# Kernel tuning notes

Hardware: AMD Instinct MI355X
Metric: run time of the kernel (lower is better)

## Reference

```python
"""Hybrid bidirectional encoder trunk: DEPTH layers of parallel head groups (Hymba-style).

Each layer: adaLN-modulated RMSNorm -> one combined input projection whose columns are
partitioned between a Fourier-mixing group (FNet-style 2-D DFT, real part, per-group linear
map) and a bidirectional gated linear attention group (GLA, chunked, low-rank data-dependent
decay, one scan per direction). Each branch is multiplied by its own SiLU gate path, the
branch outputs are concatenated and sent through one output projection, and the result is
added to the residual stream through an adaLN gate. A final RMSNorm closes the trunk.

Inputs:  x (BATCH, SEQ, D_MODEL) float32, c (BATCH, D_MODEL) float32, per-layer weights
         stacked on a leading DEPTH axis.
Output:  (BATCH, SEQ, D_MODEL)
"""
import jax, jax.numpy as jnp
from jax import lax

D_MODEL = 1024
BATCH = 8
SEQ = 2048
DEPTH = 4

EXPAND = 2
D_MIX = EXPAND * D_MODEL
D_FOURIER = D_MIX // 2
D_GLA = D_MIX - D_FOURIER
N_FOURIER_GROUPS = 4
FOURIER_GROUP = D_FOURIER // N_FOURIER_GROUPS
N_GLA_HEADS = 4
D_GLA_KEY = D_GLA // 2
GLA_HEAD_K = D_GLA_KEY // N_GLA_HEADS
GLA_HEAD_V = D_GLA // N_GLA_HEADS
GATE_RANK = 16
GATE_LOGIT_NORMALIZER = 16.0
CHUNK = 64
EPS = 1e-6
SPLIT_SIZES = (D_FOURIER, D_FOURIER, D_GLA_KEY, D_GLA_KEY, D_GLA, D_GLA, GATE_RANK, GATE_RANK)
D_IN_PROJ = D_FOURIER * 2 + D_GLA_KEY * 2 + D_GLA * 2 + GATE_RANK * 2


def _split_points():
    pts, acc = [], 0
    for s in SPLIT_SIZES[:-1]:
        acc += s
        pts.append(acc)
    return pts


def rmsnorm(x, g):
    xf = x.astype(jnp.float32)
    y = xf * lax.rsqrt(jnp.mean(xf * xf, axis=-1, keepdims=True) + EPS) * g.astype(jnp.float32)
    return y.astype(x.dtype)


def fourier_mix(u, w_map):
    b, l, _ = u.shape
    ug = u.reshape(b, l, N_FOURIER_GROUPS, FOURIER_GROUP).astype(jnp.float32)
    spec = jnp.fft.fft2(ug, axes=(1, 3), norm="ortho").real
    y = jnp.einsum("blgc,gcd->blgd", spec, w_map.astype(jnp.float32))
    return y.reshape(b, l, D_FOURIER).astype(u.dtype)


def gla_direction(q, k, v, log_a, strict):
    """Chunked gated linear attention, one direction.
    q, k, log_a: (B, H, L, dk); v: (B, H, L, dv); all float32.
    o_t = sum_{s<=t (or s<t if strict)} (q_t * exp(b_t - b_s)) . k_s  v_s, b = cumsum(log_a)."""
    b, h, l, dk = q.shape
    dv = v.shape[-1]
    n = l // CHUNK

    def chunks(t):
        return t.reshape(b, h, n, CHUNK, t.shape[-1])

    q, k, v, log_a = chunks(q), chunks(k), chunks(v), chunks(log_a)
    cum = jnp.cumsum(log_a, axis=3)
    ref = cum[:, :, :, CHUNK // 2:CHUNK // 2 + 1]
    last = cum[:, :, :, -1:]
    qi = q * jnp.exp(cum - ref)
    ki = k * jnp.exp(ref - cum)
    scores = jnp.einsum("bhncd,bhnsd->bhncs", qi, ki)
    mask = jnp.tril(jnp.ones((CHUNK, CHUNK), dtype=bool), k=-1 if strict else 0)
    scores = jnp.where(mask, scores, 0.0)
    o_intra = jnp.einsum("bhncs,bhnsv->bhncv", scores, v)
    q_dec = q * jnp.exp(cum)
    k_dec = k * jnp.exp(last - cum)
    chunk_decay = jnp.exp(last[:, :, :, 0, :])

    def step(state, inp):
        qd, kd, vc, dec = inp
        o = jnp.einsum("bhcd,bhdv->bhcv", qd, state)
        state = dec[..., None] * state + jnp.einsum("bhcd,bhcv->bhdv", kd, vc)
        return state, o

    xs = (jnp.moveaxis(q_dec, 2, 0), jnp.moveaxis(k_dec, 2, 0),
          jnp.moveaxis(v, 2, 0), jnp.moveaxis(chunk_decay, 2, 0))
    s0 = jnp.zeros((b, h, dk, dv), jnp.float32)
    _, o_inter = lax.scan(step, s0, xs)
    o_inter = jnp.moveaxis(o_inter, 0, 2)
    return (o_intra + o_inter).reshape(b, h, l, dv)


def gla_mix(q, k, v, gf_low, gb_low, w_af, b_af, w_ab, b_ab, norm_g):
    b, l, _ = q.shape

    def heads(t, d):
        return t.astype(jnp.float32).reshape(b, l, N_GLA_HEADS, d).transpose(0, 2, 1, 3)

    qh = heads(q, GLA_HEAD_K) * (GLA_HEAD_K ** -0.5)
    kh = heads(k, GLA_HEAD_K)
    vh = heads(v, GLA_HEAD_V)
    log_af = jax.nn.log_sigmoid(gf_low.astype(jnp.float32) @ w_af.astype(jnp.float32)
                                + b_af.astype(jnp.float32)) / GATE_LOGIT_NORMALIZER
    log_ab = jax.nn.log_sigmoid(gb_low.astype(jnp.float32) @ w_ab.astype(jnp.float32)
                                + b_ab.astype(jnp.float32)) / GATE_LOGIT_NORMALIZER
    o_fwd = gla_direction(qh, kh, vh, heads(log_af, GLA_HEAD_K), strict=False)
    flip = lambda t: jnp.flip(t, axis=2)
    o_bwd = flip(gla_direction(flip(qh), flip(kh), flip(vh),
                               flip(heads(log_ab, GLA_HEAD_K)), strict=True))
    o = o_fwd + o_bwd
    o = o * lax.rsqrt(jnp.mean(o * o, axis=-1, keepdims=True) + EPS)
    o = o.transpose(0, 2, 1, 3).reshape(b, l, D_GLA) * norm_g.astype(jnp.float32)
    return o.astype(q.dtype)


def setup_inputs(seed: int = 0) -> dict:
    key = jax.random.key(seed)
    ks = jax.random.split(key, 16)
    f32 = jnp.float32
    nrm = lambda k, shape, s: jax.random.normal(k, shape, f32) * s
    return {
        "x": nrm(ks[0], (BATCH, SEQ, D_MODEL), 1.0),
        "c": nrm(ks[1], (BATCH, D_MODEL), 1.0),
        "norm_g": 1.0 + nrm(ks[2], (DEPTH, D_MODEL), 0.02),
        "w_ada": nrm(ks[3], (DEPTH, D_MODEL, 3 * D_MODEL), D_MODEL ** -0.5),
        "b_ada": nrm(ks[4], (DEPTH, 3 * D_MODEL), 0.02),
        "w_in": nrm(ks[5], (DEPTH, D_MODEL, D_IN_PROJ), D_MODEL ** -0.5),
        "w_fmap": nrm(ks[6], (DEPTH, N_FOURIER_GROUPS, FOURIER_GROUP, FOURIER_GROUP), FOURIER_GROUP ** -0.5),
        "w_af": nrm(ks[7], (DEPTH, GATE_RANK, D_GLA_KEY), GATE_RANK ** -0.5),
        "b_af": nrm(ks[8], (DEPTH, D_GLA_KEY), 0.1),
        "w_ab": nrm(ks[9], (DEPTH, GATE_RANK, D_GLA_KEY), GATE_RANK ** -0.5),
        "b_ab": nrm(ks[10], (DEPTH, D_GLA_KEY), 0.1),
        "gla_norm_g": 1.0 + nrm(ks[11], (DEPTH, D_GLA), 0.02),
        "w_out": nrm(ks[12], (DEPTH, D_MIX, D_MODEL), D_MIX ** -0.5),
        "final_g": 1.0 + nrm(ks[13], (D_MODEL,), 0.02),
    }


def reference(x, c, norm_g, w_ada, b_ada, w_in, w_fmap, w_af, b_af, w_ab, b_ab,
              gla_norm_g, w_out, final_g):
    pts = _split_points()
    c_act = jax.nn.silu(c)
    for layer in range(DEPTH):
        mod = c_act @ w_ada[layer] + b_ada[layer]
        shift, scale, gate = jnp.split(mod, 3, axis=-1)
        h = rmsnorm(x, norm_g[layer]) * (1.0 + scale[:, None, :]) + shift[:, None, :]
        proj = h @ w_in[layer]
        u_f, z_f, q, k, v, r, gf_low, gb_low = jnp.split(proj, pts, axis=-1)
        y_f = fourier_mix(u_f, w_fmap[layer]) * jax.nn.silu(z_f)
        y_g = gla_mix(q, k, v, gf_low, gb_low, w_af[layer], b_af[layer],
                      w_ab[layer], b_ab[layer], gla_norm_g[layer]) * jax.nn.silu(r)
        y = jnp.concatenate([y_f, y_g], axis=-1) @ w_out[layer]
        x = x + gate[:, None, :] * y
    return rmsnorm(x, final_g)
```

## Files before the change

### kernel.hip

```cpp
#include <hip/hip_runtime.h>
#include <cstdio>
#include <cstdint>

#ifndef MK_PER_PHASE
#define MK_PER_PHASE 0
#endif

namespace pg8 {
#define PG8_LAS __attribute__((address_space(3)))
typedef unsigned short bf16_t;
typedef short bf16x8 __attribute__((ext_vector_type(8)));
typedef float f32x4 __attribute__((ext_vector_type(4)));
typedef unsigned u32x4 __attribute__((ext_vector_type(4)));
typedef unsigned u32x2 __attribute__((ext_vector_type(2)));
constexpr int BM = 256, BK = 64, HALF = 128, HTB = HALF * BK * 2  , STAGE_BYTES = 8 * HTB, NXCD = 8, WGM = 8;

__host__ __device__ __forceinline__ int lds_byte(int r, int c) { const int st = (r >> 4) * 2 + (c >> 5), rr = r & 15, cc = c & 31, ob = rr * 64 + cc * 2; return st * 1024 + (ob ^ (((ob >> 9) & 1) << 5)); }
__host__ __device__ __forceinline__ void stage_rc(int b, int& R, int& C) { const int st = b / 1024, sb = b % 1024, swz = sb ^ (((sb >> 9) & 1) << 5); R = (st >> 1) * 16 + swz / 64; C = (st & 1) * 32 + (swz % 64) / 2; }
__host__ __device__ __forceinline__ int perm32(int rho) { const int n = rho >> 4, i = rho & 15; return 8 * (i >> 2) + 4 * n + (i & 3); }

struct Unit { int pm, pn, bz; unsigned aoff, boff, coff; };
struct Gemm { const bf16_t* A; const bf16_t* A2; const bf16_t* Bt; int K, lda, ldb, ksplit; };

struct StaticOrder {
    int nM, nN, nwg, G, c;
    __host__ __device__ void init(int M, int N, int G_, int c_) { nM = M / BM; nN = N / BM; nwg = nM * nN; G = G_; c = c_; }
    __host__ __device__ bool next(int i, Unit& u) const {
        const long L = (long)i * G + c; if (L >= nwg) return false;
        int wgid = (int)L; { const int q = nwg / NXCD, r = nwg % NXCD, xcd = wgid % NXCD, off = wgid / NXCD; wgid = (xcd < r ? xcd * (q + 1) : r * (q + 1) + (xcd - r) * q) + off; }
        const int nig = WGM * nN, gid = wgid / nig, fm = gid * WGM, gsz = (nM - fm) < WGM ? (nM - fm) : WGM;
        u.pm = fm + ((wgid % nig) % gsz); u.pn = (wgid % nig) / gsz; u.bz = 0; u.aoff = 0u; u.boff = 0u; u.coff = 0u; return true;
    }
};
struct BatchOrder {
    int nM, nN, G, c;
    __host__ __device__ void init(int M, int N, int G_, int c_) { nM = M / BM; nN = N / BM; G = G_; c = c_; }
    __host__ __device__ bool next(int i, Unit& u) const {
        const int per = nM * nN; const long L = (long)i * G + c; if (L >= 8L * per) return false;
        const int bz = (int)(L % 8), t = (int)(L / 8); u.bz = bz; u.pm = t / nN; u.pn = t % nN; u.aoff = 0u; u.boff = (unsigned)bz * (1024u * 4096u * 2u); u.coff = 0u; return true;
    }
};

struct WcOrder {
    int G, c;
    __host__ __device__ bool next(int i, Unit& u) const { const int L = i * G + c; if (L >= 32) return false;
        u.pm = 0; u.pn = 0; u.bz = L; u.aoff = (unsigned)(L >> 1) * 131072u; u.boff = (unsigned)(L & 1) * 131072u; u.coff = (unsigned)L * 65536u; return true; }
};
struct FoldOrder {
    int G, c;
    __host__ __device__ bool next(int i, Unit& u) const { const int L = i * G + c; if (L >= 128) return false;
        const int z = L >> 2, part = z & 1, g = (z >> 1) & 3, l = z >> 3;
        u.pm = 0; u.pn = L & 3; u.bz = z; u.aoff = (unsigned)z * 131072u; u.boff = (unsigned)(l * 1048576 + g * 256) * 2u; u.coff = (unsigned)((l * 6144 + part * 1024 + g * 256) * 1024); return true; }
};

typedef float f32x2_t __attribute__((ext_vector_type(2)));
typedef __bf16 b16x2_t __attribute__((ext_vector_type(2)));
__device__ __forceinline__ unsigned cvt_pk_bf16(float lo, float hi) { const f32x2_t v = {lo, hi}; return __builtin_bit_cast(unsigned, __builtin_convertvector(v, b16x2_t)); }

template <class Epi, class Sched, bool ALIGN_EPI>
__device__ __forceinline__ void gemm_phase(PG8_LAS unsigned char* lds, const int tid, const Gemm g, const Sched& S, const Epi& E) {
    const int wid = __builtin_amdgcn_readfirstlane(tid >> 6), lane = tid & 63, wr = wid >> 2, wc = wid & 3, fr = lane & 15, fq = lane >> 4;
    const int K = g.K, nt = K / BK, ks = g.ksplit;
    unsigned voffA[2], voffB[2];
#pragma unroll
    for (int i = 0; i < 2; ++i) { int R, C; stage_rc(tid * 16 + i * 8192, R, C); const int Rb = Epi::PERM ? ((R & ~31) + perm32(R & 31)) : R;
        voffA[i] = (unsigned)(R * g.lda + C) * 2u; voffB[i] = (unsigned)(Rb * g.ldb + C) * 2u; }
    const size_t kstep = (size_t)(BK * 2);
    const size_t hstepA = (size_t)HALF * g.lda * 2, tstepA = 2 * hstepA, hstepB = (size_t)HALF * g.ldb * 2, tstepB = 2 * hstepB;
    const unsigned ldsw = (unsigned)wid * 1024u;
    const int aoff = lds_byte(wr * 64 + fr, fq * 8), boff = lds_byte(wc * 32 + fr, fq * 8);
#define PG8_SA(b, h) (((b) * 2 + (h)) * HTB)
#define PG8_SB(b, h) ((4 + (b) * 2 + (h)) * HTB)
#define PG8_STAGE(bufoff, gbase, voff) do { _Pragma("unroll") for (int _i = 0; _i < 2; ++_i) \
        __builtin_amdgcn_global_load_lds((const unsigned*)((const char*)(gbase) + (voff)[_i]), (PG8_LAS unsigned*)(lds + (bufoff) + ldsw + _i * 8192), 16, 0, 0); } while (0)
#define PG8_LDA(dst, b, h) do { _Pragma("unroll") for (int m = 0; m < 4; ++m) _Pragma("unroll") for (int k = 0; k < 2; ++k) dst[m][k] = *(const PG8_LAS bf16x8*)(lds + PG8_SA(b, h) + aoff + m * 2048 + k * 1024); } while (0)
#define PG8_LDB(dst, b, h) do { _Pragma("unroll") for (int n = 0; n < 2; ++n) _Pragma("unroll") for (int k = 0; k < 2; ++k) dst[n][k] = *(const PG8_LAS bf16x8*)(lds + PG8_SB(b, h) + boff + n * 2048 + k * 1024); } while (0)
#define PG8_MMA(ai, bj, At, Bt) do { __builtin_amdgcn_s_setprio(1); _Pragma("unroll") for (int m = 0; m < 4; ++m) _Pragma("unroll") for (int n = 0; n < 2; ++n) _Pragma("unroll") for (int k = 0; k < 2; ++k) \
        acc[ai][bj][m][n] = __builtin_amdgcn_mfma_f32_16x16x32_bf16(Bt[n][k], At[m][k], acc[ai][bj][m][n], 0, 0, 0); __builtin_amdgcn_s_setprio(0); } while (0)
#define PG8_WAIT_V(n) asm volatile("s_waitcnt vmcnt(" #n ")" ::: "memory")
#define PG8_WAIT_L(n) asm volatile("s_waitcnt lgkmcnt(" #n ")" ::: "memory")
#define PG8_BAR __builtin_amdgcn_s_barrier()
#define PG8_SCHED __builtin_amdgcn_sched_barrier(0)
#define PG8_APT(b1, t) ((b1) + (long long)(t) * (long long)kstep + ((t) >= ks ? d2 : 0ll))
    Unit cur, nxt; int ui = 0;
    if (!S.next(0, cur)) return;
    f32x4 acc[2][2][4][2];
#pragma unroll
    for (int a = 0; a < 2; ++a)
#pragma unroll
        for (int b = 0; b < 2; ++b)
#pragma unroll
            for (int m = 0; m < 4; ++m)
#pragma unroll
                for (int n = 0; n < 2; ++n) acc[a][b][m][n] = (f32x4){0.f, 0.f, 0.f, 0.f};
    bf16x8 At[4][2], B0[2][2], B1[2][2];
// ... 227 lines not shown
            for (int n = 0; n < 2; ++n) bv[bj][n] = *(const pg8::f32x4*)(sw + (size_t)b * NSW + 2048 + pn * 256 + col0 + bj * 128 + 4 * n);
#pragma unroll
        for (int ai = 0; ai < 2; ++ai)
#pragma unroll
            for (int m = 0; m < 4; ++m) {
                const int row = u.pm * 256 + ai * 128 + wr * 64 + m * 16 + fr;
                const pg8::f32x4 p = *(const pg8::f32x4*)(ssq + (size_t)row * 4);
                const float rs = rsqrtf(((p[0] + p[1]) + (p[2] + p[3])) * (1.f / 1024.f) + EPS);
                bf16* rowp = dst + (size_t)row * ldc + dcol + col0;
#pragma unroll
                for (int bj = 0; bj < 2; ++bj) {
                    pg8::f32x4 v0 = acc[ai][bj][m][0] * rs + bv[bj][0], v1 = acc[ai][bj][m][1] * rs + bv[bj][1];
                    if (mode == 1) {
#pragma unroll
                        for (int j = 0; j < 4; ++j) { v0[j] = silu_f(v0[j]); v1[j] = silu_f(v1[j]); }
                    } else if (mode == 2) { v0 = v0 * 0.08838834764831845f; v1 = v1 * 0.08838834764831845f; }
                    pg8::u32x4 w; w.x = pg8::cvt_pk_bf16(v0[0], v0[1]); w.y = pg8::cvt_pk_bf16(v0[2], v0[3]); w.z = pg8::cvt_pk_bf16(v1[0], v1[1]); w.w = pg8::cvt_pk_bf16(v1[2], v1[3]);
                    *(pg8::u32x4*)(rowp + bj * 128) = w;
                }
            }
    }
};
struct EpiAB {
    static constexpr bool PERM = true, AFTER_DRAIN = false;
    const float* ssq; const float* sw; bf16* abT;
    __device__ __forceinline__ void operator()(const pg8::f32x4 (&acc)[2][2][4][2], const pg8::Unit& u, int wr, int wc, int fr, int fq) const {
        const int b = u.pn >> 3, pos0 = (u.pn & 7) * 256 + wc * 32 + 8 * fq, tok0 = u.pn * 256 + wc * 32 + 8 * fq;
        pg8::f32x4 rs[2][2];
#pragma unroll
        for (int bj = 0; bj < 2; ++bj)
#pragma unroll
            for (int n = 0; n < 2; ++n)
#pragma unroll
                for (int j = 0; j < 4; ++j) {
                    const pg8::f32x4 p = *(const pg8::f32x4*)(ssq + (size_t)(tok0 + bj * 128 + 4 * n + j) * 4);
                    rs[bj][n][j] = rsqrtf(((p[0] + p[1]) + (p[2] + p[3])) * (1.f / 1024.f) + EPS);
                }
#pragma unroll
        for (int ai = 0; ai < 2; ++ai)
#pragma unroll
            for (int m = 0; m < 4; ++m) {
                const int np = u.pm * 256 + ai * 128 + wr * 64 + m * 16 + fr;
                const float bias = sw[(size_t)b * NSW + np];
                bf16* rowp = abT + ((size_t)(b * 1024 + (np & 1023)) * 4096 + (size_t)(np >> 10) * 2048 + pos0);
#pragma unroll
                for (int bj = 0; bj < 2; ++bj) {
                    const pg8::f32x4 v0 = acc[ai][bj][m][0] * rs[bj][0] + bias, v1 = acc[ai][bj][m][1] * rs[bj][1] + bias;
                    pg8::u32x4 w; w.x = pg8::cvt_pk_bf16(v0[0], v0[1]); w.y = pg8::cvt_pk_bf16(v0[2], v0[3]); w.z = pg8::cvt_pk_bf16(v1[0], v1[1]); w.w = pg8::cvt_pk_bf16(v1[2], v1[3]);
                    *(pg8::u32x4*)(rowp + bj * 128) = w;
                }
            }
    }
};
struct EpiDft {
    static constexpr bool PERM = true, AFTER_DRAIN = false;
    bf16* zf;
    __device__ __forceinline__ void operator()(const pg8::f32x4 (&acc)[2][2][4][2], const pg8::Unit& u, int wr, int wc, int fr, int fq) const {
        const int col0 = u.pn * 256 + wc * 32 + 8 * fq;
#pragma unroll
        for (int ai = 0; ai < 2; ++ai)
#pragma unroll
            for (int m = 0; m < 4; ++m) {
                const int tok = u.bz * 2048 + u.pm * 256 + ai * 128 + wr * 64 + m * 16 + fr;
                bf16* rowp = zf + (size_t)tok * 1024 + col0;
#pragma unroll
                for (int bj = 0; bj < 2; ++bj) {
                    const pg8::u32x4 z = *(const pg8::u32x4*)(rowp + bj * 128);
                    const pg8::f32x4 a0 = acc[ai][bj][m][0], a1 = acc[ai][bj][m][1];
                    pg8::u32x4 w;
                    w.x = pg8::cvt_pk_bf16(a0[0] * bflo(z.x), a0[1] * bfhi(z.x)); w.y = pg8::cvt_pk_bf16(a0[2] * bflo(z.y), a0[3] * bfhi(z.y));
                    w.z = pg8::cvt_pk_bf16(a1[0] * bflo(z.z), a1[1] * bfhi(z.z)); w.w = pg8::cvt_pk_bf16(a1[2] * bflo(z.w), a1[3] * bfhi(z.w));
                    *(pg8::u32x4*)(rowp + bj * 128) = w;
                }
            }
    }
};
struct EpiOut {
    static constexpr bool PERM = false, AFTER_DRAIN = true;
    const float* xin; float* xout; bf16* xg; float* ssq; const float* gate; const float* gmodn;
    __device__ __forceinline__ void fused(pg8::f32x4 (&acc)[2][2][4][2], const pg8::Unit& u, int wr, int wc, int fr, int fq, PG8_LAS unsigned char* lds, int wid, int lane) const {
        const int b = u.pm >> 3, col0 = u.pn * 256 + wc * 32 + 4 * fq;
        PG8_LAS float* P = (PG8_LAS float*)lds;
        pg8::f32x4 gt[2][2], gm[2][2];
#pragma unroll
        for (int bj = 0; bj < 2; ++bj)
#pragma unroll
            for (int n = 0; n < 2; ++n) {
                gt[bj][n] = *(const pg8::f32x4*)(gate + (size_t)b * 3072 + col0 + bj * 128 + n * 16);
                gm[bj][n] = gmodn ? *(const pg8::f32x4*)(gmodn + (size_t)b * 1024 + col0 + bj * 128 + n * 16) : (pg8::f32x4){0.f, 0.f, 0.f, 0.f};
            }
#pragma unroll
        for (int ai = 0; ai < 2; ++ai)
#pragma unroll
            for (int m = 0; m < 4; ++m) {
                const int rl = ai * 128 + wr * 64 + m * 16 + fr; const size_t off = (size_t)(u.pm * 256 + rl) * 1024 + col0;
                float s = 0.f;
#pragma unroll
                for (int bj = 0; bj < 2; ++bj)
#pragma unroll
                    for (int n = 0; n < 2; ++n) {
                        const pg8::f32x4 xv = *(const pg8::f32x4*)(xin + off + bj * 128 + n * 16);
                        const pg8::f32x4 o = xv + gt[bj][n] * acc[ai][bj][m][n];
                        *(pg8::f32x4*)(xout + off + bj * 128 + n * 16) = o;
                        s += (o[0] * o[0] + o[1] * o[1]) + (o[2] * o[2] + o[3] * o[3]);
                        if (gmodn) { const pg8::f32x4 h = o * gm[bj][n]; pg8::u32x2 w; w.x = pg8::cvt_pk_bf16(h[0], h[1]); w.y = pg8::cvt_pk_bf16(h[2], h[3]); *(pg8::u32x2*)(xg + off + bj * 128 + n * 16) = w; }
                    }
// ... 137 lines not shown
        smallm_item(F, F_w_in + (size_t)l * 1024 * DIN, DIN, ch * 64, DIN, nullptr, swraw + (size_t)l * 8 * DIN, DIN, sv, red); }
    __syncthreads();
}

__device__ __forceinline__ void phase_p2(const Frame& F) {
    const bf16* wct = (const bf16*)(F.ws + WS_WCT);
    const float* swraw = (const float*)(F.ws + WS_SWRAW); float* sw = (float*)(F.ws + WS_SW);
    const int gw = F.vcu * NWAVES + F.wave, NGW = F.G * NWAVES;
    for (int it = gw; it < 4 * 2048; it += NGW) { const int l = it >> 11, np = it & 2047, part = np >> 10, g = (np >> 8) & 3, d = np & 255, z = (l * 4 + g) * 2 + part;
        const v2u w4 = *(const v2u*)(wct + ((size_t)z * 256 + d) * 256 + 4 * F.lane);
        const float w0 = bflo(w4.x), w1 = bfhi(w4.x), w2 = bflo(w4.y), w3 = bfhi(w4.y);
        float mine = 0.f;
#pragma unroll
        for (int b = 0; b < 8; ++b) { const f32x4 su = *(const f32x4*)(swraw + (size_t)(l * 8 + b) * DIN + g * 256 + 4 * F.lane); float sacc = su[0] * w0 + su[1] * w1 + su[2] * w2 + su[3] * w3;
#pragma unroll
            for (int o = 1; o < 64; o <<= 1) sacc += __shfl_xor(sacc, o);
            mine = (F.lane == b) ? sacc : mine; }
        if (F.lane < 8) sw[(size_t)(l * 8 + F.lane) * NSW + np] = mine; }
    const int gt = F.vcu * NTHR + F.tid, NGT = F.G * NTHR;
    for (int e = gt; e < 4 * 8 * (NSW - 2048); e += NGT) { const int r = e % (NSW - 2048), lb = e / (NSW - 2048), np = 2048 + r;
        sw[(size_t)lb * NSW + np] = (np < NPJ) ? swraw[(size_t)lb * DIN + np - 1024] : swraw[(size_t)lb * DIN + 5120 + (np - NPJ)]; }
}

__device__ __forceinline__ void gate_rows(const Frame& F, int l) {
    const bf16* xg = (const bf16*)(F.ws + WS_XG); const bf16* wtg = (const bf16*)(F.ws + WS_WTG) + (size_t)l * 32 * 1024;
    const float* ssq = (const float*)(F.ws + WS_SSQ); const float* sw = (const float*)(F.ws + WS_SW) + (size_t)l * 8 * NSW; float* glow = (float*)(F.ws + WS_GLOW);
    const int mt = F.wave >> 1, nt = F.wave & 1, fr = F.lane & 15, fq = F.lane >> 4;
    for (int it = F.vcu; it < MTOK / 64; it += F.G) {
        const int row0 = it * 64 + 16 * mt;
        const bf16* ap = xg + (size_t)(row0 + fr) * 1024 + 8 * fq; const bf16* bp = wtg + (size_t)(16 * nt + fr) * 1024 + 8 * fq;
        pg8::f32x4 acc = {0.f, 0.f, 0.f, 0.f};
#pragma unroll 8
        for (int ks = 0; ks < 32; ++ks) { const pg8::bf16x8 a = *(const pg8::bf16x8*)(ap + 32 * ks), b = *(const pg8::bf16x8*)(bp + 32 * ks);
            acc = __builtin_amdgcn_mfma_f32_16x16x32_bf16(a, b, acc, 0, 0, 0); }
        const float bias = sw[(size_t)(row0 >> 11) * NSW + NPJ + 16 * nt + fr];
#pragma unroll
        for (int r = 0; r < 4; ++r) { const int row = row0 + 4 * fq + r; const f32x4 p = *(const f32x4*)(ssq + (size_t)row * 4); const float rs = rsqrtf(((p[0] + p[1]) + (p[2] + p[3])) * (1.f / 1024.f) + EPS);
            glow[(size_t)row * 32 + 16 * nt + fr] = acc[r] * rs + bias; }
    }
}

__host__ __device__ __forceinline__ unsigned off_b(unsigned row, unsigned ch) { return 256u * row + 16u * (ch ^ (((row & 3) << 2) | ((row >> 2) & 3))); }
__host__ __device__ __forceinline__ unsigned off_v(unsigned row, unsigned ch) { return 1024u * (row >> 3) + 512u * (ch >> 2) + 64u * (row & 7) + 16u * ((ch & 3) ^ ((row >> 2) & 3)); }
__device__ __forceinline__ void fourier_ct(const Frame& F) {
    typedef float f32x16 __attribute__((ext_vector_type(16)));
    typedef float f32x8 __attribute__((ext_vector_type(8)));
    typedef short s16x8 __attribute__((ext_vector_type(8)));
    typedef short s16x4 __attribute__((ext_vector_type(4)));
    typedef __bf16 b16x8 __attribute__((ext_vector_type(8)));
    const bf16* abT = (const bf16*)(F.ws + WS_AB); bf16* zf = (bf16*)(F.ws + WS_ZF);
    LAS unsigned char* M2L = F.lds + 131072; LAS unsigned char* TWL = F.lds + 147456;
    const int lane = F.lane, hh = lane >> 5, blk = (lane >> 4) & 1, q4 = (lane & 15) >> 2, p4 = lane & 3;
    for (int e = F.tid; e < 1536; e += NTHR) *(LAS v4u*)(M2L + e * 16) = *(const v4u*)(F.ws + WS_TM2 + (size_t)e * 16);
    s16x8 m1[2][4];
#pragma unroll
    for (int ri = 0; ri < 2; ++ri)
#pragma unroll
        for (int s4 = 0; s4 < 4; ++s4) m1[ri][s4] = *(const s16x8*)(F.ws + WS_TM1 + (size_t)(((ri * 4 + s4) * 64 + lane) * 16));
    __syncthreads();
    for (int it = F.vcu; it < 256; it += F.G) {
        const int b = it >> 5, cb = it & 31;
        const bf16* colbase = abT + (size_t)(b * 1024 + cb * 32 + 4 * F.wave) * 4096;
        LAS unsigned char* slot0 = F.lds + F.wave * 16384;
        unsigned soff[8];
#pragma unroll
        for (int i = 0; i < 8; ++i) { const int p = i >> 2, rowlo = (lane >> 2) & 7, l1 = 8 * (i & 3) + rowlo, ch = 4 * (lane >> 5) + ((lane & 3) ^ ((((i & 3) & 1) << 1) | (rowlo >> 2))); soff[i] = (unsigned)(p * 2048 + l1 * 64 + ch * 8); }
#define CT_ISSUE(j, buf) do { _Pragma("unroll") for (int i_ = 0; i_ < 8; ++i_) \
        __builtin_amdgcn_global_load_lds((const unsigned*)(colbase + (size_t)(j) * 4096 + soff[i_]), (LAS unsigned*)(slot0 + (buf) * 8192 + i_ * 1024), 16, 0, 0); } while (0)
        CT_ISSUE(0, 0); CT_ISSUE(1, 1);
        unsigned outp[2][2][16];
        float hold[2][16];
#pragma unroll
        for (int j = 0; j < 4; ++j) {
            if (j < 3) asm volatile("s_waitcnt vmcnt(8)" ::: "memory"); else asm volatile("s_waitcnt vmcnt(0)" ::: "memory");
            LAS unsigned char* slot = slot0 + (j & 1) * 8192;
            f32x16 acc[2][2];
#pragma unroll
            for (int mt = 0; mt < 2; ++mt)
#pragma unroll
                for (int ri = 0; ri < 2; ++ri)
#pragma unroll
                    for (int r = 0; r < 16; ++r) acc[mt][ri][r] = 0.f;
#pragma unroll
            for (int s4 = 0; s4 < 4; ++s4)
#pragma unroll
                for (int mt = 0; mt < 2; ++mt) {
                    LAS unsigned char* tb = slot + (s4 >> 1) * 4096;
                    const int r0 = 16 * (s4 & 1) + 8 * hh + q4, chn = 4 * mt + 2 * blk + (p4 >> 1);
                    const s16x4 lo = __builtin_amdgcn_ds_read_tr16_b64_v4i16((LAS s16x4*)(tb + off_v(r0, chn) + 8 * (p4 & 1))), hi = __builtin_amdgcn_ds_read_tr16_b64_v4i16((LAS s16x4*)(tb + off_v(r0 + 4, chn) + 8 * (p4 & 1)));
                    const s16x8 a = __builtin_shufflevector(lo, hi, 0, 1, 2, 3, 4, 5, 6, 7);
                    acc[mt][0] = __builtin_amdgcn_mfma_f32_32x32x16_bf16(a, m1[0][s4], acc[mt][0], 0, 0, 0);
                    acc[mt][1] = __builtin_amdgcn_mfma_f32_32x32x16_bf16(a, m1[1][s4], acc[mt][1], 0, 0, 0);
                }
            asm volatile("" ::: "memory");
            if (j + 2 < 4) CT_ISSUE(j + 2, j & 1);
            s16x8 yp[2][2][2];
#pragma unroll
            for (int mt = 0; mt < 2; ++mt) {
                f32x16 yr, yi;
#pragma unroll
                for (int g = 0; g < 4; ++g) { const v4u t4 = *(const LAS v4u*)(TWL + ((mt * 4 + g) * 64 + lane) * 16); const unsigned tt[4] = {t4.x, t4.y, t4.z, t4.w};
#pragma unroll
                    for (int r3 = 0; r3 < 4; ++r3) { const int r = 4 * g + r3; const float c = bflo(tt[r3]), sn = bfhi(tt[r3]); const float a0 = acc[mt][0][r], a1 = acc[mt][1][r];
                        yr[r] = a0 * c + a1 * sn; yi[r] = a1 * c - a0 * sn; } }
#pragma unroll
                for (int sp = 0; sp < 2; ++sp) {
                    const f32x8 v0 = {yr[8 * sp], yr[8 * sp + 1], yr[8 * sp + 2], yr[8 * sp + 3], yr[8 * sp + 4], yr[8 * sp + 5], yr[8 * sp + 6], yr[8 * sp + 7]};
                    const f32x8 v1 = {yi[8 * sp], yi[8 * sp + 1], yi[8 * sp + 2], yi[8 * sp + 3], yi[8 * sp + 4], yi[8 * sp + 5], yi[8 * sp + 6], yi[8 * sp + 7]};
                    yp[0][mt][sp] = __builtin_bit_cast(s16x8, __builtin_convertvector(v0, b16x8)); yp[1][mt][sp] = __builtin_bit_cast(s16x8, __builtin_convertvector(v1, b16x8)); }
            }
#pragma unroll
            for (int mk = 0; mk < 2; ++mk) {
                f32x16 a2;
#pragma unroll
                for (int r = 0; r < 16; ++r) a2[r] = 0.f;
#pragma unroll
                for (int ri = 0; ri < 2; ++ri)
#pragma unroll
                    for (int mt = 0; mt < 2; ++mt)
#pragma unroll
                        for (int sp = 0; sp < 2; ++sp) { const s16x8 mm = *(const LAS s16x8*)(M2L + ((((mk * 2 + ri) * 2 + mt) * 2 + sp) * 64 + lane) * 16);
                            a2 = __builtin_amdgcn_mfma_f32_32x32x16_bf16(mm, yp[ri][mt][sp], a2, 0, 0, 0); }
                if ((j & 1) == 0) {
#pragma unroll
                    for (int r = 0; r < 16; ++r) hold[mk][r] = a2[r];
                } else {
#pragma unroll
                    for (int r = 0; r < 16; ++r) outp[j >> 1][mk][r] = pg8::cvt_pk_bf16(hold[mk][r], a2[r]);
                }
            }
        }
#undef CT_ISSUE
        __syncthreads();
#pragma unroll
        for (int mk = 0; mk < 2; ++mk)
#pragma unroll
            for (int r = 0; r < 16; ++r) { const int lp = (lane & 31) + 32 * (32 * mk + (r & 3) + 8 * (r >> 2) + 4 * hh);
                v2u w; w.x = outp[0][mk][r]; w.y = outp[1][mk][r];
                *(LAS v2u*)(F.lds + lp * 64 + 8 * (F.wave ^ (lp & 7))) = w; }
        __syncthreads();
#pragma unroll 4
        for (int i = 0; i < 16; ++i) { const int e = F.tid + 512 * i, q = e & 3, lp = e >> 2;
            const v4u o = *(const LAS v4u*)(F.lds + lp * 64 + 16 * (q ^ ((lp & 7) >> 1)));
            const unsigned o0 = (lp & 1) ? o.z : o.x, o1 = (lp & 1) ? o.w : o.y, o2 = (lp & 1) ? o.x : o.z, o3 = (lp & 1) ? o.y : o.w;
            bf16* zp = zf + (size_t)(b * 2048 + lp) * 1024 + cb * 32 + 8 * q; const v4u z = *(const v4u*)zp;
            v4u w; w.x = pk2(bflo(o0) * bflo(z.x), bfhi(o0) * bfhi(z.x)); w.y = pk2(bflo(o1) * bflo(z.y), bfhi(o1) * bfhi(z.y));
            w.z = pk2(bflo(o2) * bflo(z.z), bfhi(o2) * bfhi(z.z)); w.w = pk2(bflo(o3) * bflo(z.w), bfhi(o3) * bfhi(z.w));
            *(v4u*)zp = w; }
        __syncthreads();
    }
}

typedef float f32x16 __attribute__((ext_vector_type(16)));
typedef float f32x8 __attribute__((ext_vector_type(8)));
typedef short s16x8 __attribute__((ext_vector_type(8)));
typedef short s16x4 __attribute__((ext_vector_type(4)));
typedef __bf16 b16x8 __attribute__((ext_vector_type(8)));
__device__ __forceinline__ s16x4 tr_rd(LAS unsigned char* p) { return __builtin_amdgcn_ds_read_tr16_b64_v4i16((LAS s16x4*)p); }
__device__ __forceinline__ s16x8 cat8(s16x4 a, s16x4 b) { return __builtin_shufflevector(a, b, 0, 1, 2, 3, 4, 5, 6, 7); }
__device__ __forceinline__ s16x8 pack8(float a0, float a1, float a2, float a3, float a4, float a5, float a6, float a7) {
    const f32x8 v = {a0, a1, a2, a3, a4, a5, a6, a7}; return __builtin_bit_cast(s16x8, __builtin_convertvector(v, b16x8)); }
#define PACK_STEP(x, s) pack8(x[8 * (s)], x[8 * (s) + 1], x[8 * (s) + 2], x[8 * (s) + 3], x[8 * (s) + 4], x[8 * (s) + 5], x[8 * (s) + 6], x[8 * (s) + 7])
#define MFMA32(a, b, c) __builtin_amdgcn_mfma_f32_32x32x16_bf16((a), (b), (c), 0, 0, 0)

__device__ __forceinline__ void gla_prep(const Frame& F, int l) {
    bf16* Q = (bf16*)(F.ws + WS_Q); bf16* Kb = (bf16*)(F.ws + WS_K); bf16* QB = (bf16*)(F.ws + WS_QIB); bf16* KB2 = (bf16*)(F.ws + WS_KIB);
    const float* glow = (const float*)(F.ws + WS_GLOW); float* DEC = (float*)(F.ws + WS_DEC);
    LAS float* gl = (LAS float*)F.lds;
    LAS float* cumL = (LAS float*)(F.lds + 8192);
    const int d1 = F.tid & 127, half = (F.tid >> 7) & 1, dir1 = F.tid >> 8;
    float w[16]; float bias = 0.f; int hcur = -1;
    f32x4 gnx; v4u qnx[2], knx[2];
#define PREP_LOAD(it_) do { const int ch_ = (it_) & 31, h_ = ((it_) >> 5) & 3, b_ = (it_) >> 7; const int tok0_ = b_ * 2048 + ch_ * 64; \
        gnx = *(const f32x4*)(glow + (size_t)tok0_ * 32 + F.tid * 4); \
        _Pragma("unroll") for (int k_ = 0; k_ < 2; ++k_) { const int g_ = F.tid + 512 * k_; const size_t go_ = (size_t)(tok0_ + (g_ >> 4)) * 512 + h_ * 128 + 8 * (g_ & 15); qnx[k_] = *(const v4u*)(Q + go_); knx[k_] = *(const v4u*)(Kb + go_); } } while (0)
    if (F.vcu < 8 * 4 * 32) PREP_LOAD(F.vcu);
    for (int it = F.vcu; it < 8 * 4 * 32; it += F.G) {
        const int ch = it & 31, h = (it >> 5) & 3, b = it >> 7; const int tok0 = b * 2048 + ch * 64;
        if (h != hcur) { const float* wa = (dir1 ? F_w_ab : F_w_af) + (size_t)l * 16 * 512 + h * 128 + d1; bias = (dir1 ? F_b_ab : F_b_af)[l * 512 + h * 128 + d1];
#pragma unroll
            for (int r = 0; r < 16; ++r) w[r] = wa[r * 512];
            hcur = h; }
        __syncthreads();
        *(LAS f32x4*)(gl + F.tid * 4) = gnx;
        v4u qc[2], kc[2];
#pragma unroll
        for (int k = 0; k < 2; ++k) { qc[k] = qnx[k]; kc[k] = knx[k]; }
        __syncthreads();
        if (it + F.G < 8 * 4 * 32) PREP_LOAD(it + F.G);
        { float run = 0.f;
          for (int ii = 0; ii < 32; ++ii) { const int i = half * 32 + ii, pos = dir1 ? 63 - i : i; float z = bias;
#pragma unroll
              for (int r4 = 0; r4 < 4; ++r4) { const f32x4 g = *(const LAS f32x4*)(gl + pos * 32 + dir1 * 16 + 4 * r4); z += g[0] * w[4 * r4] + g[1] * w[4 * r4 + 1] + g[2] * w[4 * r4 + 2] + g[3] * w[4 * r4 + 3]; }
              const float zl = z * 1.4426950408889634f; const float ls = fminf(zl, 0.f) - __builtin_amdgcn_logf(1.f + __builtin_amdgcn_exp2f(-fabsf(zl)));
              run += ls * 0.0625f; cumL[(dir1 * 64 + i) * 128 + d1] = run; } }
        __syncthreads();
        if (F.tid < 256) { const int d = F.tid & 127, dir = F.tid >> 7; const float t0 = cumL[(dir * 64 + 31) * 128 + d]; const float ref = cumL[(dir * 64 + 32) * 128 + d] + t0, last = cumL[(dir * 64 + 63) * 128 + d] + t0;
            float* dp = DEC + ((size_t)(((b * 4 + h) * 2 + dir) * 32 + (dir ? 31 - ch : ch))) * 384 + d;
            dp[0] = __builtin_amdgcn_exp2f(ref); dp[128] = __builtin_amdgcn_exp2f(last); dp[256] = __builtin_amdgcn_exp2f(last - ref); }
#pragma unroll
        for (int k = 0; k < 2; ++k) { const int g = F.tid + 512 * k, pos = g >> 4, dg = g & 15; const size_t go = (size_t)(tok0 + pos) * 512 + h * 128 + 8 * dg;
// ... 159 lines not shown
        for (int h = 0; h < 2; ++h) { const v4u rr = *(const v4u*)(R + off + 8 * h); const f32x4 g0 = *(const f32x4*)(gg + 16 * F.lane + 8 * h), g1 = *(const f32x4*)(gg + 16 * F.lane + 8 * h + 4);
            v4u w;
            w.x = pk2(o[8 * h + 0] * rs * g0[0] * bflo(rr.x), o[8 * h + 1] * rs * g0[1] * bfhi(rr.x)); w.y = pk2(o[8 * h + 2] * rs * g0[2] * bflo(rr.y), o[8 * h + 3] * rs * g0[3] * bfhi(rr.y));
            w.z = pk2(o[8 * h + 4] * rs * g1[0] * bflo(rr.z), o[8 * h + 5] * rs * g1[1] * bfhi(rr.z)); w.w = pk2(o[8 * h + 6] * rs * g1[2] * bflo(rr.w), o[8 * h + 7] * rs * g1[3] * bfhi(rr.w));
            *(v4u*)(R + off + 8 * h) = w; }
    }
}

__device__ __forceinline__ void final_norm(const Frame& F) {
    const float* ssq = (const float*)(F.ws + WS_SSQ);
    const int gw = F.vcu * NWAVES + F.wave, NGW = F.G * NWAVES;
    for (int row = gw; row < MTOK; row += NGW) { const f32x4 p = *(const f32x4*)(ssq + (size_t)row * 4); const float rs = rsqrtf(((p[0] + p[1]) + (p[2] + p[3])) * (1.f / 1024.f) + EPS);
#pragma unroll
        for (int j = 0; j < 4; ++j) { const int k = 4 * F.lane + 256 * j; float* p4 = F.ka->out + (size_t)row * 1024 + k; const f32x4 xv = *(const f32x4*)p4; const f32x4 g = *(const f32x4*)(F_final_g + k);
            *(f32x4*)p4 = xv * rs * g; } }
}

constexpr int N_PRO = 3, PH_PER_LAYER = 5, N_PHASES = N_PRO + DEPTH * PH_PER_LAYER + 1;

__global__ void __launch_bounds__(NTHR, 2) mk_fwd(Args args) {
    extern __shared__ __attribute__((aligned(16))) unsigned char lds[];
    LAS unsigned char* const L = (LAS unsigned char*)lds;
    volatile LAS unsigned* MISC = (volatile LAS unsigned*)(L + MISC_OFF);
    if (threadIdx.x < 32) MISC[threadIdx.x] = 0u;
    __syncthreads();
    const int lo = args.ph_lo, hi = args.ph_hi;
    XcdBarrier bar; bar.bar = (unsigned*)(args.ws + WS_CTL) + CW_BAR; bar.x = 0; bar.st = nullptr;
    if (hi - lo > 1) bar = xcd_barrier_post((unsigned*)(args.ws + WS_CTL) + CW_BAR, MISC + 8);
#define IN(k) (lo <= (k) && (k) < hi)
#define SEAM(k) do { if (IN(k) && IN((k) + 1)) xcd_barrier(bar); } while (0)

    if (IN(0)) { const Frame F = make_frame(L); phase_p0(F); } SEAM(0);
    if (IN(1)) {
        { const Frame F = make_frame(L);
          pg8::Gemm g{(const bf16*)(F.ws + WS_WFT), nullptr, (const bf16*)(F.ws + WS_TR), 256, 256, 256, 4};
          pg8::WcOrder S{F.G, (int)blockIdx.x}; EpiStore E{(bf16*)(F.ws + WS_WCT), 256};
          pg8::gemm_phase<EpiStore, pg8::WcOrder, true>(F.lds, F.tid, g, S, E); }
        { const Frame F = make_frame(L); phase_p1(F); }
    } SEAM(1);
    if (IN(2)) {
        { const Frame F = make_frame(L);
          pg8::Gemm g{(const bf16*)(F.ws + WS_WCT), nullptr, (const bf16*)(F.ws + WS_WU), 256, 256, 1024, 4};
          pg8::FoldOrder S{F.G, (int)blockIdx.x}; EpiStore E{(bf16*)(F.ws + WS_WTIN), 1024};
          pg8::gemm_phase<EpiStore, pg8::FoldOrder, true>(F.lds, F.tid, g, S, E); }
        { const Frame F = make_frame(L); phase_p2(F); }
    } SEAM(2);

    for (int l = 0; l < DEPTH; ++l) {
        const int pb = N_PRO + l * PH_PER_LAYER;
        if (IN(pb + 0)) {
            const bool gate_first = ((blockIdx.x >> 3) & 1) != 0;
            if (gate_first) { const Frame F = make_frame(L); gate_rows(F, l); }
            { const Frame F = make_frame(L);
              const bf16* wtin = (const bf16*)(F.ws + WS_WTIN) + (size_t)l * NPJ * 1024; const float* sw = (const float*)(F.ws + WS_SW) + (size_t)l * 8 * NSW;
              pg8::Gemm g{wtin, nullptr, (const bf16*)(F.ws + WS_XG),  1024, 1024, 1024, 16};
              pg8::StaticOrder S; S.init(2048, MTOK, F.G, (int)blockIdx.x);
              EpiAB E{(const float*)(F.ws + WS_SSQ), sw, (bf16*)(F.ws + WS_AB)};
              pg8::gemm_phase<EpiAB, pg8::StaticOrder, true>(F.lds, F.tid, g, S, E); }
            { const Frame F = make_frame(L);
              const bf16* wtin = (const bf16*)(F.ws + WS_WTIN) + (size_t)l * NPJ * 1024; const float* sw = (const float*)(F.ws + WS_SW) + (size_t)l * 8 * NSW;
              pg8::Gemm g{(const bf16*)(F.ws + WS_XG), nullptr, wtin + (size_t)2048 * 1024,  1024, 1024, 1024, 16};
              pg8::StaticOrder S; S.init(MTOK, 4096, F.G, (int)blockIdx.x);
              EpiProj E{(const float*)(F.ws + WS_SSQ), sw, F.ws};
              pg8::gemm_phase<EpiProj, pg8::StaticOrder, true>(F.lds, F.tid, g, S, E); }
            if (!gate_first) { const Frame F = make_frame(L); gate_rows(F, l); }
        }
        SEAM(pb + 0);
        if (IN(pb + 1)) {
            const Frame F = make_frame(L);
            fourier_ct(F);
            { const Frame F2 = make_frame(L); gla_prep(F2, l); }
        }
        SEAM(pb + 1);
        if (IN(pb + 2)) { const Frame F = make_frame(L); gla_scan(F); }
        SEAM(pb + 2);
        if (IN(pb + 3)) { const Frame F = make_frame(L); gla_finalize(F, l); }
        SEAM(pb + 3);
        if (IN(pb + 4)) {
            const Frame F = make_frame(L);
            const float* mod = (const float*)(F.ws + WS_MOD);
            pg8::Gemm g{(const bf16*)(F.ws + WS_ZF), (const bf16*)(F.ws + WS_R), (const bf16*)(F.ws + WS_WTOUT) + (size_t)l * 1024 * 2048, 2048, 1024, 2048, 16};
            pg8::StaticOrder S; S.init(MTOK, 1024, F.G, (int)blockIdx.x);
            EpiOut E{l == 0 ? F_x : (const float*)F.ka->out, F.ka->out, (bf16*)(F.ws + WS_XG), (float*)(F.ws + WS_SSQ), mod + (size_t)l * 8 * 3072 + 2048,
                     l + 1 < DEPTH ? (const float*)(F.ws + WS_GMOD) + (size_t)(l + 1) * 8 * 1024 : nullptr};
            if (F.G == 256) pg8::gemm_phase<EpiOut, pg8::StaticOrder, false>(F.lds, F.tid, g, S, E);
        }
        SEAM(pb + 4);
    }
    if (IN(N_PHASES - 1)) { const Frame F = make_frame(L); final_norm(F); }
#undef IN
#undef SEAM
}

extern "C" void kernel_launch(void* const* d_in, const int* in_sizes, int n_in, void* d_out, int out_size, void* d_ws, size_t ws_size, hipStream_t stream) {
    static int grid = 0;
    if (grid == 0) {
        if (n_in != 14 || out_size != MTOK * D || ws_size < WS_END) { fprintf(stderr, "kernel_launch: unexpected problem (n_in %d, out %d, ws %zu < %zu)\n", n_in, out_size, ws_size, (size_t)WS_END); grid = -1; return; }
        int dev = 0, cus = 0;
        if (hipGetDevice(&dev) != hipSuccess || hipDeviceGetAttribute(&cus, hipDeviceAttributeMultiprocessorCount, dev) != hipSuccess) { grid = -1; return; }
        if (hipFuncSetAttribute((const void*)mk_fwd, hipFuncAttributeMaxDynamicSharedMemorySize, LDS_BYTES) != hipSuccess) { fprintf(stderr, "kernel_launch: hipFuncSetAttribute failed\n"); grid = -1; return; }
        (void)hipGetLastError();
        grid = cus;
        if (grid != 256) fprintf(stderr, "kernel_launch: %d CUs; built for 256\n", grid);
    }
    if (grid < 0) return;
    (void)hipMemsetAsync((char*)d_ws + WS_CTL, 0, CTL_ZERO_BYTES, stream);
    Args a{};
    for (int i = 0; i < 14; ++i) a.in[i] = (const float*)d_in[i];
    a.out = (float*)d_out; a.ws = (unsigned char*)d_ws;
#if MK_PER_PHASE
    for (int p = 0; p < N_PHASES; ++p) { a.ph_lo = p; a.ph_hi = p + 1; hipLaunchKernelGGL(mk_fwd, dim3(grid), dim3(NTHR), LDS_BYTES, stream, a); }
#else
    a.ph_lo = 0; a.ph_hi = N_PHASES; hipLaunchKernelGGL(mk_fwd, dim3(grid), dim3(NTHR), LDS_BYTES, stream, a);
#endif
}
```

Baseline: 2.076 ms.

## Merge input-projection GEMMs into one schedule and rework Fourier stage loads

The two input-projection GEMMs (the transposed AB branch and the projection branch) now run as one persistent GEMM phase. A combined work order walks the tiles of both, and a combined epilogue dispatches on the unit. This removes the tail and idle time between two back-to-back phases. The Fourier column-transform stage also changes: its twiddle matrix moves from registers into LDS, the async global-to-LDS double buffer is replaced by register-staged loads followed by LDS writes, and the z-gate loads are batched eight at a time. The merged GEMM only runs when the grid size is exactly 256, so other grid sizes would silently skip the projection. The new LDS reads and extra syncs in the Fourier loop could also cost throughput.

```diff
diff --git a/kernel.hip b/kernel.hip
--- a/kernel.hip
+++ b/kernel.hip
@@ -41,6 +41,14 @@
     }
 };
 
+struct InOrder {
+    StaticOrder ab, pj; int G, nab; unsigned offW, offX;
+    __host__ __device__ void init(int G_, int c_, unsigned offW_, unsigned offX_) { G = G_; ab.init(2048, 16384, G_, c_); pj.init(16384, 4096, G_, c_); nab = ab.nwg / G_; offW = offW_; offX = offX_; }
+    __host__ __device__ bool next(int i, Unit& u) const {
+        if (i < nab) { const bool ok = ab.next(i, u); u.bz = 0; u.aoff = offW; u.boff = offX; return ok; }
+        const bool ok = pj.next(i - nab, u); u.bz = 1; u.aoff = offX; u.boff = offW + 2048u * 1024u * 2u; return ok;
+    }
+};
 struct WcOrder {
     int G, c;
     __host__ __device__ bool next(int i, Unit& u) const { const int L = i * G + c; if (L >= 32) return false;
@@ -374,6 +382,13 @@
             }
     }
 };
+struct EpiIn {
+    static constexpr bool PERM = true, AFTER_DRAIN = false;
+    EpiAB eab; EpiProj epj;
+    __device__ __forceinline__ void operator()(const pg8::f32x4 (&acc)[2][2][4][2], const pg8::Unit& u, int wr, int wc, int fr, int fq) const {
+        if (u.bz == 0) eab(acc, u, wr, wc, fr, fq); else epj(acc, u, wr, wc, fr, fq);
+    }
+};
 struct EpiDft {
     static constexpr bool PERM = true, AFTER_DRAIN = false;
     bf16* zf;
@@ -617,28 +632,24 @@
     LAS unsigned char* M2L = F.lds + 131072; LAS unsigned char* TWL = F.lds + 147456;
     const int lane = F.lane, hh = lane >> 5, blk = (lane >> 4) & 1, q4 = (lane & 15) >> 2, p4 = lane & 3;
     for (int e = F.tid; e < 1536; e += NTHR) *(LAS v4u*)(M2L + e * 16) = *(const v4u*)(F.ws + WS_TM2 + (size_t)e * 16);
-    s16x8 m1[2][4];
-#pragma unroll
-    for (int ri = 0; ri < 2; ++ri)
-#pragma unroll
-        for (int s4 = 0; s4 < 4; ++s4) m1[ri][s4] = *(const s16x8*)(F.ws + WS_TM1 + (size_t)(((ri * 4 + s4) * 64 + lane) * 16));
+    LAS unsigned char* M1L = F.lds + 65536;
     __syncthreads();
     for (int it = F.vcu; it < 256; it += F.G) {
         const int b = it >> 5, cb = it & 31;
+        *(LAS v4u*)(M1L + F.tid * 16) = *(const v4u*)(F.ws + WS_TM1 + (size_t)F.tid * 16);
+        __syncthreads();
         const bf16* colbase = abT + (size_t)(b * 1024 + cb * 32 + 4 * F.wave) * 4096;
-        LAS unsigned char* slot0 = F.lds + F.wave * 16384;
-        unsigned soff[8];
-#pragma unroll
-        for (int i = 0; i < 8; ++i) { const int p = i >> 2, rowlo = (lane >> 2) & 7, l1 = 8 * (i & 3) + rowlo, ch = 4 * (lane >> 5) + ((lane & 3) ^ ((((i & 3) & 1) << 1) | (rowlo >> 2))); soff[i] = (unsigned)(p * 2048 + l1 * 64 + ch * 8); }
-#define CT_ISSUE(j, buf) do { _Pragma("unroll") for (int i_ = 0; i_ < 8; ++i_) \
-        __builtin_amdgcn_global_load_lds((const unsigned*)(colbase + (size_t)(j) * 4096 + soff[i_]), (LAS unsigned*)(slot0 + (buf) * 8192 + i_ * 1024), 16, 0, 0); } while (0)
-        CT_ISSUE(0, 0); CT_ISSUE(1, 1);
+        LAS unsigned char* slot = F.lds + F.wave * 8192;
+        const unsigned wlo0 = 512u * ((lane & 7) >> 2) + 64u * (lane >> 3) + 16u * ((lane & 3) ^ ((lane >> 5) & 3)), wlo1 = 512u * ((lane & 7) >> 2) + 64u * (lane >> 3) + 16u * ((lane & 3) ^ ((2 + (lane >> 5)) & 3));
+        v4u inr[8];
+#define CT_LOAD(j) do { _Pragma("unroll") for (int i_ = 0; i_ < 8; ++i_) inr[i_] = *(const v4u*)(colbase + (size_t)(j) * 4096 + (lane + 64 * i_) * 8); } while (0)
+#define CT_WRITE() do { _Pragma("unroll") for (int i_ = 0; i_ < 8; ++i_) *(LAS v4u*)(slot + 4096 * (i_ >> 2) + 1024 * (i_ & 3) + ((i_ & 1) ? wlo1 : wlo0)) = inr[i_]; } while (0)
+        CT_LOAD(0);
         unsigned outp[2][2][16];
-        float hold[2][16];
 #pragma unroll
         for (int j = 0; j < 4; ++j) {
-            if (j < 3) asm volatile("s_waitcnt vmcnt(8)" ::: "memory"); else asm volatile("s_waitcnt vmcnt(0)" ::: "memory");
-            LAS unsigned char* slot = slot0 + (j & 1) * 8192;
+            CT_WRITE();
+            if (j + 1 < 4) CT_LOAD(j + 1);
             f32x16 acc[2][2];
 #pragma unroll
             for (int mt = 0; mt < 2; ++mt)
@@ -654,11 +665,9 @@
                     const int r0 = 16 * (s4 & 1) + 8 * hh + q4, chn = 4 * mt + 2 * blk + (p4 >> 1);
                     const s16x4 lo = __builtin_amdgcn_ds_read_tr16_b64_v4i16((LAS s16x4*)(tb + off_v(r0, chn) + 8 * (p4 & 1))), hi = __builtin_amdgcn_ds_read_tr16_b64_v4i16((LAS s16x4*)(tb + off_v(r0 + 4, chn) + 8 * (p4 & 1)));
                     const s16x8 a = __builtin_shufflevector(lo, hi, 0, 1, 2, 3, 4, 5, 6, 7);
-                    acc[mt][0] = __builtin_amdgcn_mfma_f32_32x32x16_bf16(a, m1[0][s4], acc[mt][0], 0, 0, 0);
-                    acc[mt][1] = __builtin_amdgcn_mfma_f32_32x32x16_bf16(a, m1[1][s4], acc[mt][1], 0, 0, 0);
+                    acc[mt][0] = __builtin_amdgcn_mfma_f32_32x32x16_bf16(a, *(const LAS s16x8*)(M1L + ((0 * 4 + s4) * 64 + lane) * 16), acc[mt][0], 0, 0, 0);
+                    acc[mt][1] = __builtin_amdgcn_mfma_f32_32x32x16_bf16(a, *(const LAS s16x8*)(M1L + ((1 * 4 + s4) * 64 + lane) * 16), acc[mt][1], 0, 0, 0);
                 }
-            asm volatile("" ::: "memory");
-            if (j + 2 < 4) CT_ISSUE(j + 2, j & 1);
             s16x8 yp[2][2][2];
 #pragma unroll
             for (int mt = 0; mt < 2; ++mt) {
@@ -688,14 +697,15 @@
                             a2 = __builtin_amdgcn_mfma_f32_32x32x16_bf16(mm, yp[ri][mt][sp], a2, 0, 0, 0); }
                 if ((j & 1) == 0) {
 #pragma unroll
-                    for (int r = 0; r < 16; ++r) hold[mk][r] = a2[r];
+                    for (int r = 0; r < 16; ++r) outp[j >> 1][mk][r] = pg8::cvt_pk_bf16(a2[r], 0.f);
                 } else {
 #pragma unroll
-                    for (int r = 0; r < 16; ++r) outp[j >> 1][mk][r] = pg8::cvt_pk_bf16(hold[mk][r], a2[r]);
+                    for (int r = 0; r < 16; ++r) outp[j >> 1][mk][r] |= pg8::cvt_pk_bf16(0.f, a2[r]);
                 }
             }
         }
-#undef CT_ISSUE
+#undef CT_LOAD
+#undef CT_WRITE
         __syncthreads();
 #pragma unroll
         for (int mk = 0; mk < 2; ++mk)
@@ -704,14 +714,20 @@
                 v2u w; w.x = outp[0][mk][r]; w.y = outp[1][mk][r];
                 *(LAS v2u*)(F.lds + lp * 64 + 8 * (F.wave ^ (lp & 7))) = w; }
         __syncthreads();
-#pragma unroll 4
-        for (int i = 0; i < 16; ++i) { const int e = F.tid + 512 * i, q = e & 3, lp = e >> 2;
+#pragma nounroll
+        for (int i0 = 0; i0 < 16; i0 += 8) {
+        v4u zr[8];
+#pragma unroll
+        for (int i = 0; i < 8; ++i) { const int e = F.tid + 512 * (i0 + i), q = e & 3, lp = e >> 2; zr[i] = *(const v4u*)(zf + (size_t)(b * 2048 + lp) * 1024 + cb * 32 + 8 * q); }
+#pragma unroll
+        for (int i = 0; i < 8; ++i) { const int e = F.tid + 512 * (i0 + i), q = e & 3, lp = e >> 2;
             const v4u o = *(const LAS v4u*)(F.lds + lp * 64 + 16 * (q ^ ((lp & 7) >> 1)));
             const unsigned o0 = (lp & 1) ? o.z : o.x, o1 = (lp & 1) ? o.w : o.y, o2 = (lp & 1) ? o.x : o.z, o3 = (lp & 1) ? o.y : o.w;
-            bf16* zp = zf + (size_t)(b * 2048 + lp) * 1024 + cb * 32 + 8 * q; const v4u z = *(const v4u*)zp;
+            bf16* zp = zf + (size_t)(b * 2048 + lp) * 1024 + cb * 32 + 8 * q; const v4u z = zr[i];
             v4u w; w.x = pk2(bflo(o0) * bflo(z.x), bfhi(o0) * bfhi(z.x)); w.y = pk2(bflo(o1) * bflo(z.y), bfhi(o1) * bfhi(z.y));
             w.z = pk2(bflo(o2) * bflo(z.z), bfhi(o2) * bfhi(z.z)); w.w = pk2(bflo(o3) * bflo(z.w), bfhi(o3) * bfhi(z.w));
             *(v4u*)zp = w; }
+        }
         __syncthreads();
     }
 }
@@ -977,17 +993,11 @@
             const bool gate_first = ((blockIdx.x >> 3) & 1) != 0;
             if (gate_first) { const Frame F = make_frame(L); gate_rows(F, l); }
             { const Frame F = make_frame(L);
-              const bf16* wtin = (const bf16*)(F.ws + WS_WTIN) + (size_t)l * NPJ * 1024; const float* sw = (const float*)(F.ws + WS_SW) + (size_t)l * 8 * NSW;
-              pg8::Gemm g{wtin, nullptr, (const bf16*)(F.ws + WS_XG),  1024, 1024, 1024, 16};
-              pg8::StaticOrder S; S.init(2048, MTOK, F.G, (int)blockIdx.x);
-              EpiAB E{(const float*)(F.ws + WS_SSQ), sw, (bf16*)(F.ws + WS_AB)};
-              pg8::gemm_phase<EpiAB, pg8::StaticOrder, true>(F.lds, F.tid, g, S, E); }
-            { const Frame F = make_frame(L);
-              const bf16* wtin = (const bf16*)(F.ws + WS_WTIN) + (size_t)l * NPJ * 1024; const float* sw = (const float*)(F.ws + WS_SW) + (size_t)l * 8 * NSW;
-              pg8::Gemm g{(const bf16*)(F.ws + WS_XG), nullptr, wtin + (size_t)2048 * 1024,  1024, 1024, 1024, 16};
-              pg8::StaticOrder S; S.init(MTOK, 4096, F.G, (int)blockIdx.x);
-              EpiProj E{(const float*)(F.ws + WS_SSQ), sw, F.ws};
-              pg8::gemm_phase<EpiProj, pg8::StaticOrder, true>(F.lds, F.tid, g, S, E); }
+              const float* sw = (const float*)(F.ws + WS_SW) + (size_t)l * 8 * NSW;
+              pg8::Gemm g{(const bf16*)F.ws, nullptr, (const bf16*)F.ws, 1024, 1024, 1024, 16};
+              pg8::InOrder S; S.init(F.G, (int)blockIdx.x, (unsigned)(WS_WTIN + (size_t)l * NPJ * 1024 * 2), (unsigned)WS_XG);
+              EpiIn E{EpiAB{(const float*)(F.ws + WS_SSQ), sw, (bf16*)(F.ws + WS_AB)}, EpiProj{(const float*)(F.ws + WS_SSQ), sw, F.ws}};
+              if (F.G == 256) pg8::gemm_phase<EpiIn, pg8::InOrder, true>(F.lds, F.tid, g, S, E); }
             if (!gate_first) { const Frame F = make_frame(L); gate_rows(F, l); }
         }
         SEAM(pb + 0);
```

Result: faster. 2.033 ms (-2.1%).
